# Kernel tuning notes

Measured on AMD Instinct MI355X. Metric: run time of the kernel, lower is better.

Reference implementation:

```python
"""Hybrid diffusion / flow-matching backbone step: parallel head groups per layer
(GQA attention with qk-RMSNorm and 2-D axial rotary | short gated conv | multi-scale
pooling), each branch SiLU-gated (Mamba-block style), one combined input projection,
one output projection, adaLN shift/scale/gate modulation, context as an un-noised prefix.

Inputs:
  x_prompt (BATCH, SEQ, D_MODEL)            context tokens of new requests (group i)
  x_sample (DEC_BATCH, DEC_SEQ, D_MODEL)    noisy latent grid tokens (group ii)
  cache_k  (DEC_BATCH, DEPTH, PAST_LEN, N_KV_HEADS, HEAD_DIM)  cached context keys (qk-normed, no rotary)
  cache_v  (DEC_BATCH, DEPTH, PAST_LEN, N_KV_HEADS, HEAD_DIM)  cached context values
  c        (DEC_BATCH, D_MODEL)             conditioning vector of latent requests
  c_ctx    (D_MODEL,)                       learned constant conditioning of context tokens
  weights (stacked over DEPTH)
Output tuple:
  (y_prompt (BATCH, SEQ, D_MODEL),
   y_sample (DEC_BATCH, DEC_SEQ, D_MODEL),
   new_k    (BATCH, DEPTH, SEQ, N_KV_HEADS, HEAD_DIM),
   new_v    (BATCH, DEPTH, SEQ, N_KV_HEADS, HEAD_DIM))
"""
import jax, jax.numpy as jnp
from jax import lax
import numpy as np

D_MODEL = 1024
BATCH = 16
SEQ = 256
DEPTH = 2
DEC_BATCH = 4
DEC_SEQ = 2048
PAST_LEN = 256

GRID_W = 64
N_HEADS = 8
N_KV_HEADS = 2
HEAD_DIM = D_MODEL // 16
ATTN_W = N_HEADS * HEAD_DIM
KV_W = N_KV_HEADS * HEAD_DIM
CONV_W = D_MODEL // 4
POOL_W = D_MODEL // 4
POOL_WINDOWS = (2, 4, 8, 16)
POOL_GROUP = POOL_W // len(POOL_WINDOWS)
MIX_W = ATTN_W + CONV_W + POOL_W
SPLIT_SIZES = (ATTN_W, KV_W, KV_W, ATTN_W, CONV_W, CONV_W, CONV_W, CONV_W, POOL_W, POOL_W)
IN_W = sum(SPLIT_SIZES)
SPLIT_IDX = [int(i) for i in np.cumsum(SPLIT_SIZES)[:-1]]
CONV_K = 3
ROPE_THETA = 10000.0
Q_BLOCK = 128
EPS = 1e-6


def _rmsnorm(x, g):
    xf = x.astype(jnp.float32)
    y = xf * lax.rsqrt(jnp.mean(xf * xf, axis=-1, keepdims=True) + EPS)
    return (y * g.astype(jnp.float32)).astype(x.dtype)


def _rope_angles(n):
    rows = n // GRID_W
    row = jnp.repeat(jnp.arange(rows), GRID_W).astype(jnp.float32)
    col = jnp.tile(jnp.arange(GRID_W), rows).astype(jnp.float32)
    half = HEAD_DIM // 2
    inv = 1.0 / (ROPE_THETA ** (jnp.arange(0, half, 2, dtype=jnp.float32) / half))
    return row[:, None] * inv, col[:, None] * inv


def _rot(x, ang):
    xf = x.astype(jnp.float32)
    x1, x2 = jnp.split(xf, 2, axis=-1)
    cs = jnp.cos(ang)[None, :, None, :]
    sn = jnp.sin(ang)[None, :, None, :]
    return jnp.concatenate([x1 * cs - x2 * sn, x2 * cs + x1 * sn], axis=-1).astype(x.dtype)


def _apply_rope(x, angs):
    half = HEAD_DIM // 2
    return jnp.concatenate([_rot(x[..., :half], angs[0]), _rot(x[..., half:], angs[1])], axis=-1)


def _attend(q, k, v):
    B, S, H, D = q.shape
    KV = k.shape[2]
    G = H // KV
    nb = S // Q_BLOCK
    qb = q.reshape(B, nb, Q_BLOCK, KV, G, D).transpose(1, 0, 2, 3, 4, 5)
    scale = HEAD_DIM ** -0.5

    def one(qblk):
        s = jnp.einsum('bqkgd,btkd->bkgqt', qblk, k).astype(jnp.float32) * scale
        p = jax.nn.softmax(s, axis=-1)
        return jnp.einsum('bkgqt,btkd->bqkgd', p.astype(v.dtype), v)

    o = lax.map(one, qb)
    return o.transpose(1, 0, 2, 3, 4, 5).reshape(B, S, H * D)


def _short_conv(x, w, b):
    n = x.shape[1]
    xp = jnp.pad(x, ((0, 0), (1, 1), (0, 0)))
    return xp[:, 0:n] * w[0] + xp[:, 1:n + 1] * w[1] + xp[:, 2:n + 2] * w[2] + b


def _pool_mix(u, w_pool, scale):
    n = u.shape[1]
    uf = u.astype(jnp.float32)
    cs = jnp.concatenate([jnp.zeros_like(uf[:, :1]), jnp.cumsum(uf, axis=1)], axis=1)
    t = jnp.arange(n)
    outs = []
    for gi, win in enumerate(POOL_WINDOWS):
        sl = slice(gi * POOL_GROUP, (gi + 1) * POOL_GROUP)
        lo = jnp.clip(t - win // 2, 0, n - 1)
        hi = jnp.clip(t - win // 2 + win - 1, 0, n - 1)
        cnt = (hi - lo + 1).astype(jnp.float32)
        d = (cs[:, hi + 1, sl] - cs[:, lo, sl]) / cnt[None, :, None] - uf[:, :, sl]
        outs.append(jnp.einsum('bnc,cd->bnd', d.astype(u.dtype), w_pool[gi]))
    return jnp.concatenate(outs, axis=-1) * scale


def _layer(x, mod, norm_g, w_in, q_g, k_g, conv_w, conv_b, pool_w, pool_scale, w_out,
           angs, ctx_k, ctx_v):
    B, n, _ = x.shape
    shift, scl, gate = jnp.split(mod, 3, axis=-1)
    xn = _rmsnorm(x, norm_g) * (1 + scl) + shift
    proj = xn @ w_in
    q, k, v, z_a, h_c, b_c, c_c, z_c, u_p, z_p = jnp.split(proj, SPLIT_IDX, axis=-1)
    q = _rmsnorm(q.reshape(B, n, N_HEADS, HEAD_DIM), q_g)
    k = _rmsnorm(k.reshape(B, n, N_KV_HEADS, HEAD_DIM), k_g)
    v = v.reshape(B, n, N_KV_HEADS, HEAD_DIM)
    if angs is None:
        k_all, v_all = k, v
    else:
        q = _apply_rope(q, angs)
        k_all = jnp.concatenate([_apply_rope(k, angs), ctx_k], axis=1)
        v_all = jnp.concatenate([v, ctx_v], axis=1)
    attn = _attend(q, k_all, v_all) * jax.nn.silu(z_a)
    conv = b_c * _short_conv(c_c * h_c, conv_w, conv_b) * jax.nn.silu(z_c)
    pool = _pool_mix(u_p, pool_w, pool_scale) * jax.nn.silu(z_p)
    out = jnp.concatenate([attn, conv, pool], axis=-1) @ w_out
    return x + gate * out, k, v


def setup_inputs(seed: int = 0) -> dict:
    key = jax.random.key(seed)
    ks = jax.random.split(key, 20)
    f32 = jnp.float32
    nrm = lambda k, shape, s: jax.random.normal(k, shape, f32) * s
    return {
        "x_prompt": nrm(ks[0], (BATCH, SEQ, D_MODEL), 1.0),
        "x_sample": nrm(ks[1], (DEC_BATCH, DEC_SEQ, D_MODEL), 1.0),
        "cache_k": nrm(ks[2], (DEC_BATCH, DEPTH, PAST_LEN, N_KV_HEADS, HEAD_DIM), 1.0),
        "cache_v": nrm(ks[3], (DEC_BATCH, DEPTH, PAST_LEN, N_KV_HEADS, HEAD_DIM), 1.0),
        "c": nrm(ks[4], (DEC_BATCH, D_MODEL), 1.0),
        "c_ctx": nrm(ks[5], (D_MODEL,), 1.0),
        "norm_g": 1.0 + nrm(ks[6], (DEPTH, D_MODEL), 0.05),
        "w_ada": nrm(ks[7], (DEPTH, D_MODEL, 3 * D_MODEL), 0.5 * D_MODEL ** -0.5),
        "b_ada": nrm(ks[8], (DEPTH, 3 * D_MODEL), 0.02),
        "w_in": nrm(ks[9], (DEPTH, D_MODEL, IN_W), D_MODEL ** -0.5),
        "q_norm_g": 1.0 + nrm(ks[10], (DEPTH, HEAD_DIM), 0.05),
        "k_norm_g": 1.0 + nrm(ks[11], (DEPTH, HEAD_DIM), 0.05),
        "conv_w": nrm(ks[12], (DEPTH, CONV_K, CONV_W), CONV_K ** -0.5),
        "conv_b": nrm(ks[13], (DEPTH, CONV_W), 0.02),
        "pool_w": nrm(ks[14], (DEPTH, len(POOL_WINDOWS), POOL_GROUP, POOL_GROUP), POOL_GROUP ** -0.5),
        "pool_scale": 1.0 + nrm(ks[15], (DEPTH, POOL_W), 0.1),
        "w_out": nrm(ks[16], (DEPTH, MIX_W, D_MODEL), MIX_W ** -0.5),
        "final_g": 1.0 + nrm(ks[17], (D_MODEL,), 0.05),
    }


def reference(x_prompt, x_sample, cache_k, cache_v, c, c_ctx, norm_g, w_ada, b_ada, w_in,
              q_norm_g, k_norm_g, conv_w, conv_b, pool_w, pool_scale, w_out, final_g):
    h = x_prompt
    new_ks, new_vs = [], []
    for l in range(DEPTH):
        mod = (jax.nn.silu(c_ctx) @ w_ada[l] + b_ada[l])[None, None, :]
        h, k_l, v_l = _layer(h, mod, norm_g[l], w_in[l], q_norm_g[l], k_norm_g[l], conv_w[l],
                             conv_b[l], pool_w[l], pool_scale[l], w_out[l], None, None, None)
        new_ks.append(k_l)
        new_vs.append(v_l)
    y_prompt = _rmsnorm(h, final_g)
    new_k = jnp.stack(new_ks, axis=1)
    new_v = jnp.stack(new_vs, axis=1)

    angs = _rope_angles(x_sample.shape[1])
    z = x_sample
    for l in range(DEPTH):
        mod = (jax.nn.silu(c) @ w_ada[l] + b_ada[l])[:, None, :]
        z, _, _ = _layer(z, mod, norm_g[l], w_in[l], q_norm_g[l], k_norm_g[l], conv_w[l],
                         conv_b[l], pool_w[l], pool_scale[l], w_out[l], angs,
                         cache_k[:, l], cache_v[:, l])
    y_sample = _rmsnorm(z, final_g)
    return (y_prompt, y_sample, new_k, new_v)
```

## Files before the change

kernel.hip:

```cpp
#include <hip/hip_runtime.h>
#include <hip/hip_cooperative_groups.h>
#include <cstdint>
#include <cstdio>
namespace cg = cooperative_groups;

#define LAS __attribute__((address_space(3)))
typedef unsigned short bf16_t;
typedef short bf16x8 __attribute__((ext_vector_type(8)));
typedef short s16x4 __attribute__((ext_vector_type(4)));
typedef float f32x4 __attribute__((ext_vector_type(4)));
typedef float f32x16 __attribute__((ext_vector_type(16)));
typedef unsigned u32x4 __attribute__((ext_vector_type(4)));
typedef unsigned u32x2 __attribute__((ext_vector_type(2)));

constexpr int NTOK = 12288, NCTX = 4096, DM = 1024, INW = 2816;
constexpr size_t OUT_NK = 12582912, OUT_NV = 13631488;
constexpr float EPSF = 1e-6f;
constexpr float QSCALE = 0.125f * 1.4426950408889634f;

struct Params {
    const float *x_prompt, *x_sample, *cache_k, *cache_v, *c, *c_ctx, *norm_g, *w_ada, *b_ada, *w_in, *q_g, *k_g, *conv_w, *conv_b,
        *pool_w, *pool_scale, *w_out, *final_g;
    float* out;
    unsigned* bar;
    float* modv;
    float* rope;
    bf16_t* WinT;
    bf16_t* WoutT;
    bf16_t* PoolT;
    bf16_t* kc;
    bf16_t* vc;
    float* h;
    bf16_t* xn;
    bf16_t* proj;
    bf16_t* mix;
    int use_cg;
    int pad;
};

__device__ __forceinline__ unsigned pk_bf16(float lo, float hi) {
    unsigned r;
    asm("v_cvt_pk_bf16_f32 %0, %1, %2" : "=v"(r) : "v"(lo), "v"(hi));
    return r;
}
__device__ __forceinline__ float bf_lo(unsigned u) { return __uint_as_float(u << 16); }
__device__ __forceinline__ float bf_hi(unsigned u) { return __uint_as_float(u & 0xffff0000u); }
__device__ __forceinline__ float silu_f(float z) { return z / (1.0f + __expf(-z)); }
__device__ __forceinline__ float max3_f(float a, float b, float c) { float r; asm("v_max3_f32 %0, %1, %2, %3" : "=v"(r) : "v"(a), "v"(b), "v"(c)); return r; }
__device__ __forceinline__ int otid() { int t = threadIdx.x; asm volatile("" : "+v"(t)); return t; }

#define XB_TMO 128
#define XB_XCNT(j) (256 + 64 * (j))
#define XB_XSUB(j) (1280 + 64 * (j))
#define XB_XGEN(j) (2304 + 64 * (j))
#define XB_TOP 3328
#define XB_TOPGEN 3392
#define XCD_BAR_WORDS 3456
#define XB_SPIN_CAP (1u << 20)

__device__ __forceinline__ unsigned xb_ld(unsigned* p) { return __hip_atomic_load(p, __ATOMIC_RELAXED, __HIP_MEMORY_SCOPE_AGENT); }
__device__ __forceinline__ unsigned xb_add(unsigned* p, unsigned v) { return __hip_atomic_fetch_add(p, v, __ATOMIC_RELAXED, __HIP_MEMORY_SCOPE_AGENT); }
__device__ __forceinline__ unsigned xb_xcc_id() { return (unsigned)__builtin_amdgcn_s_getreg((3 << 11) | 20) & 0xFu; }
#define XB_SPIN(cond, bar)                                                   \
    do {                                                                     \
        unsigned _sp = 0;                                                    \
        while (cond) {                                                       \
            __builtin_amdgcn_s_sleep(1);                                     \
            if ((++_sp & 255u) == 0u) {                                      \
                if (xb_ld(&(bar)[XB_TMO])) break;                            \
                if (_sp > XB_SPIN_CAP) { atomicAdd(&(bar)[XB_TMO], 1u); break; } \
            }                                                                \
        }                                                                    \
    } while (0)

struct XcdBarrier {
    unsigned* bar;
    unsigned x;
    volatile LAS unsigned* st;
};

__device__ __forceinline__ XcdBarrier xcd_barrier_post(unsigned* bar, volatile LAS unsigned* st) {
    XcdBarrier b;
    b.bar = bar;
    b.x = xb_xcc_id();
    b.st = st;
    if (threadIdx.x == 0) (void)xb_add(&bar[XB_XCNT(b.x)], 1u);
    return b;
}
__device__ __forceinline__ void xcd_barrier_complete(unsigned* bar, unsigned x, unsigned& nloc, unsigned& nx) {
    const unsigned G = gridDim.x * gridDim.y * gridDim.z;
    unsigned sum, cnt, mine, sp = 0u;
    for (;;) {
        sum = 0u; cnt = 0u; mine = 0u;
#pragma unroll
        for (unsigned j = 0; j < 16; ++j) {
            const unsigned c = xb_ld(&bar[XB_XCNT(j)]);
            sum += c; cnt += (c > 0u) ? 1u : 0u; mine = (j == x) ? c : mine;
        }
        if (sum == G) break;
        __builtin_amdgcn_s_sleep(1);
        if ((++sp & 255u) == 0u) {
            if (xb_ld(&bar[XB_TMO])) break;
            if (sp > XB_SPIN_CAP) { atomicAdd(&bar[XB_TMO], 1u); break; }
        }
    }
    nloc = mine > 0u ? mine : 1u;
    nx = cnt > 0u ? cnt : 1u;
}
__device__ __forceinline__ void xcd_barrier(const XcdBarrier& b) {
    asm volatile("s_waitcnt vmcnt(0)" ::: "memory");
    __syncthreads();
    if (threadIdx.x == 0) {
        unsigned* bar = b.bar;
        __builtin_amdgcn_s_waitcnt(0);
        unsigned nloc = b.st[0], nx = b.st[1];
        if (nloc == 0u) { xcd_barrier_complete(bar, b.x, nloc, nx); b.st[0] = nloc; b.st[1] = nx; }
        const unsigned old = xb_add(&bar[XB_XSUB(b.x)], 1u);
        const unsigned gen = old / nloc;
        if (old + 1u == (gen + 1u) * nloc) {
            __builtin_amdgcn_fence(__ATOMIC_RELEASE, "agent");
            asm volatile("s_waitcnt vmcnt(0)" ::: "memory");
            const unsigned og = xb_add(&bar[XB_TOP], 1u);
            const unsigned tg = og / nx;
            if (og + 1u == (tg + 1u) * nx) xb_add(&bar[XB_TOPGEN], 1u);
            else XB_SPIN(xb_ld(&bar[XB_TOPGEN]) == tg, bar);
            __builtin_amdgcn_fence(__ATOMIC_ACQUIRE, "agent");
            xb_add(&bar[XB_XGEN(b.x)], 1u);
            asm volatile("s_waitcnt vmcnt(0)" ::: "memory");
        } else {
            XB_SPIN(xb_ld(&bar[XB_XGEN(b.x)]) == gen, bar);
            __builtin_amdgcn_fence(__ATOMIC_ACQUIRE, "agent");
            asm volatile("s_waitcnt vmcnt(0)" ::: "memory");
        }
    }
    __syncthreads();
}

__device__ __forceinline__ void prep_mod_item(const Params& p, int item, unsigned char* smem) {
    const int tid = otid();
    float* sc = (float*)smem;
    float* red = (float*)(smem + 20480);
    const int l = item / 96, j0 = (item % 96) * 32;
    for (int idx = tid; idx < 5120; idx += 256) {
        const int v = idx >> 10, k = idx & 1023;
        const float cv = (v == 0) ? p.c_ctx[k] : p.c[(v - 1) * 1024 + k];
        sc[idx] = cv / (1.0f + expf(-cv));
    }
    __syncthreads();
    const int cgp = tid & 7, kg = tid >> 3;
    float acc[5][4];
#pragma unroll
    for (int v = 0; v < 5; ++v)
#pragma unroll
        for (int e = 0; e < 4; ++e) acc[v][e] = 0.f;
    const float* wp = p.w_ada + (size_t)l * 1024 * 3072 + j0 + cgp * 4;
#pragma unroll 8
    for (int kk = 0; kk < 32; ++kk) {
        const int k = kk * 32 + kg;
        const f32x4 w = *(const f32x4*)(wp + (size_t)k * 3072);
#pragma unroll
        for (int v = 0; v < 5; ++v) {
            const float s = sc[v * 1024 + k];
#pragma unroll
            for (int e = 0; e < 4; ++e) acc[v][e] += s * w[e];
        }
    }
#pragma unroll
    for (int v = 0; v < 5; ++v)
#pragma unroll
        for (int e = 0; e < 4; ++e) red[kg * 160 + v * 32 + cgp * 4 + e] = acc[v][e];
    __syncthreads();
    if (tid < 160) {
        float s = 0.f;
        for (int g = 0; g < 32; ++g) s += red[g * 160 + tid];
        const int v = tid >> 5, cc = tid & 31;
        p.modv[(size_t)(l * 5 + v) * 3072 + j0 + cc] = s + p.b_ada[l * 3072 + j0 + cc];
    }
    __syncthreads();
}

__device__ __forceinline__ void prep_transpose_tile(const float* src, bf16_t* dst, int N, int k0, int n0, unsigned char* smem) {
    const int tid = otid();
    bf16_t* T = (bf16_t*)smem;
    {
        const int row = tid >> 2, seg = tid & 3;
        const float* s = src + (size_t)(k0 + row) * N + n0 + seg * 16;
        f32x4 v[4];
#pragma unroll
        for (int i = 0; i < 4; ++i) v[i] = *(const f32x4*)(s + i * 4);
#pragma unroll
        for (int i = 0; i < 4; ++i)
#pragma unroll
            for (int e = 0; e < 4; ++e) {
                const unsigned u = pk_bf16(v[i][e], 0.f);
                T[(seg * 16 + i * 4 + e) * 72 + row] = (bf16_t)(u & 0xffffu);
            }
    }
    __syncthreads();
    {
        const int n = tid >> 2, seg = tid & 3;
        const u32x4 a = *(const u32x4*)(T + n * 72 + seg * 16);
        const u32x4 b = *(const u32x4*)(T + n * 72 + seg * 16 + 8);
        bf16_t* d = dst + (size_t)(n0 + n) * 1024 + k0 + seg * 16;
        *(u32x4*)d = a;
        *(u32x4*)(d + 8) = b;
    }
    __syncthreads();
}

__device__ __forceinline__ void phase_prep(const Params& p, unsigned char* smem) {
    const int NMOD = 192, NTI = 2 * 16 * 44, NTO = 2 * 16 * 16;
    for (int it = blockIdx.x; it < NMOD + NTI + NTO; it += gridDim.x) {
        if (it < NMOD) {
            prep_mod_item(p, it, smem);
        } else if (it < NMOD + NTI) {
            const int t = it - NMOD, l = t / 704, r = t % 704, kt = r / 44, nt = r % 44;
            prep_transpose_tile(p.w_in + (size_t)l * 1024 * INW, p.WinT + (size_t)l * INW * 1024, INW, kt * 64, nt * 64, smem);
        } else {
            const int t = it - NMOD - NTI, l = t / 256, r = t % 256, kt = r / 16, nt = r % 16;
            prep_transpose_tile(p.w_out + (size_t)l * 1024 * 1024, p.WoutT + (size_t)l * 1024 * 1024, 1024, kt * 64, nt * 64, smem);
        }
    }
    const int gsz = gridDim.x * 256;
    for (int i = blockIdx.x * 256 + otid(); i < 558080; i += gsz) {
        if (i < 524288) {
            const int which = i >> 18, j = i & 262143;
            const int d = j & 63, t = (j >> 6) & 255, kvh = (j >> 14) & 1, bl = j >> 15;
            const size_t si = ((size_t)(bl * 256 + t) * 2 + kvh) * 64 + d;
            const float v = which ? p.cache_v[si] : p.cache_k[si];
            (which ? p.vc : p.kc)[j] = (bf16_t)(pk_bf16(v, 0.f) & 0xffffu);
        } else if (i < 524288 + 32768) {
            const int j = i - 524288;
            const int cc = j & 63, d = (j >> 6) & 63, lg = j >> 12;
            const float v = p.pool_w[((size_t)lg * 64 + cc) * 64 + d];
            p.PoolT[j] = (bf16_t)(pk_bf16(v, 0.f) & 0xffffu);
        } else {
            const int j = i - 524288 - 32768;
            const int a = j & 15, r = j >> 4;
            const float inv = 1.0f / powf(10000.0f, (float)(2 * a) / 32.0f);
            const float ang = (float)r * inv;
            const float kf = rintf(ang * 0.15915494309189535f);
            float rr = fmaf(-kf, 6.2831854820251465f, ang);
            rr = fmaf(-kf, -1.7484555e-7f, rr);
            p.rope[j] = cosf(rr);
            p.rope[1024 + j] = sinf(rr);
        }
    }
}

__device__ __forceinline__ float wave_sum(float v) {
#pragma unroll
    for (int o = 32; o >= 1; o >>= 1) v += __shfl_xor(v, o);
    return v;
}

__device__ __forceinline__ void phase_xn(const Params& p, int layer) {
    const int tid = otid(), lane = tid & 63, wave = tid >> 6;
    for (int tok = blockIdx.x * 4 + wave; tok < NTOK; tok += gridDim.x * 4) {
        const float* src = layer == 0 ? (tok < NCTX ? p.x_prompt + (size_t)tok * DM : p.x_sample + (size_t)(tok - NCTX) * DM) : p.h + (size_t)tok * DM;
        const int v = tok < NCTX ? 0 : 1 + ((tok - NCTX) >> 11);
        const float* mv = p.modv + (size_t)(layer * 5 + v) * 3072;
        f32x4 x[4];
        float ss = 0.f;
#pragma unroll
        for (int i = 0; i < 4; ++i) {
            x[i] = *(const f32x4*)(src + i * 256 + lane * 4);
            ss += x[i][0] * x[i][0] + x[i][1] * x[i][1] + x[i][2] * x[i][2] + x[i][3] * x[i][3];
        }
        ss = wave_sum(ss);
        const float rstd = rsqrtf(ss * (1.0f / 1024.0f) + EPSF);
#pragma unroll
        for (int i = 0; i < 4; ++i) {
            const int k = i * 256 + lane * 4;
            const f32x4 g = *(const f32x4*)(p.norm_g + layer * 1024 + k);
            const f32x4 sh = *(const f32x4*)(mv + k);
            const f32x4 sc = *(const f32x4*)(mv + 1024 + k);
            float o[4];
#pragma unroll
            for (int e = 0; e < 4; ++e) o[e] = x[i][e] * rstd * g[e] * (1.0f + sc[e]) + sh[e];
            u32x2 w;
            w.x = pk_bf16(o[0], o[1]);
            w.y = pk_bf16(o[2], o[3]);
            *(u32x2*)(p.xn + (size_t)tok * DM + k) = w;
        }
    }
}

__device__ __forceinline__ void phase_final(const Params& p) {
    const int tid = otid(), lane = tid & 63, wave = tid >> 6;
    for (int tok = blockIdx.x * 4 + wave; tok < NTOK; tok += gridDim.x * 4) {
        float* row = p.out + (size_t)tok * DM;
        f32x4 x[4];
        float ss = 0.f;
#pragma unroll
        for (int i = 0; i < 4; ++i) {
            x[i] = *(const f32x4*)(row + i * 256 + lane * 4);
            ss += x[i][0] * x[i][0] + x[i][1] * x[i][1] + x[i][2] * x[i][2] + x[i][3] * x[i][3];
        }
        ss = wave_sum(ss);
        const float rstd = rsqrtf(ss * (1.0f / 1024.0f) + EPSF);
#pragma unroll
        for (int i = 0; i < 4; ++i) {
            const int k = i * 256 + lane * 4;
            const f32x4 g = *(const f32x4*)(p.final_g + k);
            f32x4 o;
#pragma unroll
            for (int e = 0; e < 4; ++e) o[e] = x[i][e] * rstd * g[e];
            *(f32x4*)(row + k) = o;
        }
    }
}

template <int MODE, int MI>
__device__ __forceinline__ void gemm_epilogue(const Params& p, int layer, int mw, int nw, f32x4 (&acc)[MI][4], int fr, int fq) {
    if (MODE == 0) {
        const bool ctx = mw < NCTX;
        if (nw < 640) {
            const bool isq = nw < 512;
            const float* gp = (isq ? p.q_g : p.k_g) + layer * 64;
            f32x4 gv[4];
#pragma unroll
            for (int ni = 0; ni < 4; ++ni) gv[ni] = *(const f32x4*)(gp + ni * 16 + fq * 4);
#pragma unroll
            for (int mi = 0; mi < MI; ++mi) {
                const int tok = mw + mi * 16 + fr;
                float ss = 0.f;
#pragma unroll
                for (int ni = 0; ni < 4; ++ni)
#pragma unroll
                    for (int e = 0; e < 4; ++e) ss += acc[mi][ni][e] * acc[mi][ni][e];
                ss += __shfl_xor(ss, 16);
                ss += __shfl_xor(ss, 32);
                const float rstd = rsqrtf(ss * (1.0f / 64.0f) + EPSF);
                f32x4 val[4];
#pragma unroll
                for (int ni = 0; ni < 4; ++ni) val[ni] = acc[mi][ni] * rstd * gv[ni];
                if (!isq && ctx) {
                    float* nk = p.out + OUT_NK + ((size_t)((tok >> 8) * 2 + layer) * 256 + (tok & 255)) * 128 + (nw - 512) + fq * 4;
#pragma unroll
                    for (int ni = 0; ni < 4; ++ni) *(f32x4*)(nk + ni * 16) = val[ni];
                }
                if (!ctx) {
                    const int pos = (tok - NCTX) & 2047, prow = pos >> 6, pcol = pos & 63;
                    const f32x4 cr = *(const f32x4*)(p.rope + prow * 16 + fq * 4), sr = *(const f32x4*)(p.rope + 1024 + prow * 16 + fq * 4);
                    const f32x4 cc = *(const f32x4*)(p.rope + pcol * 16 + fq * 4), sn = *(const f32x4*)(p.rope + 1024 + pcol * 16 + fq * 4);
                    const f32x4 a0 = val[0], a1 = val[1], a2 = val[2], a3 = val[3];
                    val[0] = a0 * cr - a1 * sr;
                    val[1] = a1 * cr + a0 * sr;
                    val[2] = a2 * cc - a3 * sn;
                    val[3] = a3 * cc + a2 * sn;
                }
                if (isq) {
#pragma unroll
                    for (int ni = 0; ni < 4; ++ni) val[ni] = val[ni] * QSCALE;
                }
                bf16_t* pr = p.proj + (size_t)tok * INW + nw + fq * 4;
#pragma unroll
                for (int ni = 0; ni < 4; ++ni) {
                    u32x2 w;
                    w.x = pk_bf16(val[ni][0], val[ni][1]);
                    w.y = pk_bf16(val[ni][2], val[ni][3]);
                    *(u32x2*)(pr + ni * 16) = w;
                }
            }
        } else {
            const bool isv = nw < 768;
#pragma unroll
            for (int mi = 0; mi < MI; ++mi) {
                const int tok = mw + mi * 16 + fr;
                bf16_t* pr = p.proj + (size_t)tok * INW + nw + fq * 4;
#pragma unroll
                for (int ni = 0; ni < 4; ++ni) {
                    u32x2 w;
                    w.x = pk_bf16(acc[mi][ni][0], acc[mi][ni][1]);
                    w.y = pk_bf16(acc[mi][ni][2], acc[mi][ni][3]);
                    *(u32x2*)(pr + ni * 16) = w;
                }
                if (isv && ctx) {
                    float* nv = p.out + OUT_NV + ((size_t)((tok >> 8) * 2 + layer) * 256 + (tok & 255)) * 128 + (nw - 640) + fq * 4;
#pragma unroll
                    for (int ni = 0; ni < 4; ++ni) *(f32x4*)(nv + ni * 16) = acc[mi][ni];
                }
            }
        }
    } else {
        const int v = mw < NCTX ? 0 : 1 + ((mw - NCTX) >> 11);
        const float* gate = p.modv + (size_t)(layer * 5 + v) * 3072 + 2048 + nw + fq * 4;
        f32x4 gt[4];
#pragma unroll
        for (int ni = 0; ni < 4; ++ni) gt[ni] = *(const f32x4*)(gate + ni * 16);
#pragma unroll
        for (int mi = 0; mi < MI; ++mi) {
            const int tok = mw + mi * 16 + fr;
            const float* ho = (layer == 0 ? (tok < NCTX ? p.x_prompt + (size_t)tok * DM : p.x_sample + (size_t)(tok - NCTX) * DM) : p.h + (size_t)tok * DM) + nw + fq * 4;
            float* hn = (layer == 0 ? p.h : p.out) + (size_t)tok * DM + nw + fq * 4;
#pragma unroll
            for (int ni = 0; ni < 4; ++ni) {
                const f32x4 o = *(const f32x4*)(ho + ni * 16);
                *(f32x4*)(hn + ni * 16) = o + gt[ni] * acc[mi][ni];
            }
        }
    }
}

template <int MODE>
__device__ __forceinline__ void gemm_tile(const Params& p, int layer, int mt, int nt, unsigned char* smem) {
    const int tid = otid(), lane = tid & 63, wave = tid >> 6, wm = wave >> 1, wn = wave & 1;
    const int fr = lane & 15, fq = lane >> 4;
    const int m0 = mt * 128, n0 = nt * 128;
    const bf16_t* A = (MODE == 0 ? p.xn : p.mix) + (size_t)m0 * 1024;
    const bf16_t* B = (MODE == 0 ? p.WinT + (size_t)layer * INW * 1024 : p.WoutT + (size_t)layer * 1024 * 1024) + (size_t)n0 * 1024;
    f32x4 acc[4][4];
#pragma unroll
    for (int i = 0; i < 4; ++i)
#pragma unroll
        for (int j = 0; j < 4; ++j) acc[i][j] = (f32x4){0.f, 0.f, 0.f, 0.f};

    const int srow = tid >> 3, scc = tid & 7;
    const bf16_t* ag = A + (size_t)srow * 1024 + scc * 8;
    const bf16_t* bg = B + (size_t)srow * 1024 + scc * 8;
    const int wofs = srow * 128 + ((scc ^ (srow & 7)) * 16);
    u32x4 raA[4], rbA[4], raB[4], rbB[4];
    auto gload = [&](int kt, u32x4* ra, u32x4* rb) {
#pragma unroll
        for (int i = 0; i < 4; ++i) {
            ra[i] = *(const u32x4*)(ag + (size_t)i * 32 * 1024 + kt * 64);
            rb[i] = *(const u32x4*)(bg + (size_t)i * 32 * 1024 + kt * 64);
        }
    };
    auto swrite = [&](int buf, const u32x4* ra, const u32x4* rb) {
        unsigned char* Aw = smem + buf * 32768;
#pragma unroll
        for (int i = 0; i < 4; ++i) {
            *(u32x4*)(Aw + wofs + i * 4096) = ra[i];
            *(u32x4*)(Aw + 16384 + wofs + i * 4096) = rb[i];
        }
    };
    gload(0, raA, rbA);
    gload(1, raB, rbB);
    swrite(0, raA, rbA);
    __syncthreads();
    const int aro = (wm * 64 + fr) * 128, bro = (wn * 64 + fr) * 128, sw = fr & 7;
    auto step = [&](int kt, u32x4* la, u32x4* lb, const u32x4* wa, const u32x4* wb) {
        const unsigned char* As = smem + (kt & 1) * 32768;
        const unsigned char* Bs = As + 16384;
        bf16x8 af[2][4], bf[2][4];
#pragma unroll
        for (int kk = 0; kk < 2; ++kk) {
            const int co = ((kk * 4 + fq) ^ sw) * 16;
#pragma unroll
            for (int i = 0; i < 4; ++i) {
                af[kk][i] = *(const bf16x8*)(As + aro + i * 2048 + co);
                bf[kk][i] = *(const bf16x8*)(Bs + bro + i * 2048 + co);
            }
        }
        if (kt + 2 < 16) gload(kt + 2, la, lb);
        __builtin_amdgcn_sched_barrier(0);
#pragma unroll
        for (int mi = 0; mi < 4; ++mi)
#pragma unroll
            for (int ni = 0; ni < 4; ++ni) acc[mi][ni] = __builtin_amdgcn_mfma_f32_16x16x32_bf16(bf[0][ni], af[0][mi], acc[mi][ni], 0, 0, 0);
        __builtin_amdgcn_sched_barrier(0);
        if (kt + 1 < 16) swrite((kt + 1) & 1, wa, wb);
        __builtin_amdgcn_sched_barrier(0);
#pragma unroll
        for (int mi = 0; mi < 4; ++mi)
#pragma unroll
            for (int ni = 0; ni < 4; ++ni) acc[mi][ni] = __builtin_amdgcn_mfma_f32_16x16x32_bf16(bf[1][ni], af[1][mi], acc[mi][ni], 0, 0, 0);
        __syncthreads();
    };
    for (int kt = 0; kt < 16; kt += 2) {
        step(kt, raA, rbA, raB, rbB);
        step(kt + 1, raB, rbB, raA, rbA);
    }

    gemm_epilogue<MODE, 4>(p, layer, m0 + wm * 64, n0 + wn * 64, acc, fr, fq);
}

template <int MODE>
__device__ __forceinline__ void gemm_tile256(const Params& p, int layer, int mt, int nt, unsigned char* smem) {
    const int tid = otid(), lane = tid & 63, wave = tid >> 6, wm = wave >> 1, wn = wave & 1;
    const int fr = lane & 15, fq = lane >> 4;
    const int m0 = mt * 256, n0 = nt * 128;
    const bf16_t* A = (MODE == 0 ? p.xn : p.mix) + (size_t)m0 * 1024;
    const bf16_t* B = (MODE == 0 ? p.WinT + (size_t)layer * INW * 1024 : p.WoutT + (size_t)layer * 1024 * 1024) + (size_t)n0 * 1024;
    f32x4 acc[8][4];
#pragma unroll
    for (int i = 0; i < 8; ++i)
#pragma unroll
        for (int j = 0; j < 4; ++j) acc[i][j] = (f32x4){0.f, 0.f, 0.f, 0.f};
    const int srow = tid >> 2, scc = tid & 3;
    const bf16_t* ag = A + (size_t)srow * 1024 + scc * 8;
    const bf16_t* bg = B + (size_t)srow * 1024 + scc * 8;
    const int wofs = srow * 64 + ((scc ^ ((4 - ((srow >> 2) & 3)) & 3)) * 16);
    u32x4 raA[4], rbA[2], raB[4], rbB[2];
    auto gload = [&](int kt, u32x4* ra, u32x4* rb) {
#pragma unroll
        for (int i = 0; i < 4; ++i) ra[i] = *(const u32x4*)(ag + (size_t)i * 64 * 1024 + kt * 32);
#pragma unroll
        for (int i = 0; i < 2; ++i) rb[i] = *(const u32x4*)(bg + (size_t)i * 64 * 1024 + kt * 32);
    };
    auto swrite = [&](int buf, const u32x4* ra, const u32x4* rb) {
        unsigned char* Aw = smem + buf * 24576;
#pragma unroll
        for (int i = 0; i < 4; ++i) *(u32x4*)(Aw + wofs + i * 4096) = ra[i];
#pragma unroll
        for (int i = 0; i < 2; ++i) *(u32x4*)(Aw + 16384 + wofs + i * 4096) = rb[i];
    };
    gload(0, raA, rbA);
    gload(1, raB, rbB);
    swrite(0, raA, rbA);
    __syncthreads();
    const int co = (fq ^ ((4 - ((fr >> 2) & 3)) & 3)) * 16;
    const int aro = (wm * 128 + fr) * 64 + co, bro = (wn * 64 + fr) * 64 + co;
    auto step = [&](int kt, u32x4* la, u32x4* lb, const u32x4* wa, const u32x4* wb) {
        const unsigned char* As = smem + (kt & 1) * 24576;
        const unsigned char* Bs = As + 16384;
        bf16x8 af[8], bf[4];
#pragma unroll
        for (int i = 0; i < 4; ++i) bf[i] = *(const bf16x8*)(Bs + bro + i * 1024);
#pragma unroll
        for (int i = 0; i < 8; ++i) af[i] = *(const bf16x8*)(As + aro + i * 1024);
        if (kt + 2 < 32) gload(kt + 2, la, lb);
        __builtin_amdgcn_sched_barrier(0);
#pragma unroll
        for (int mi = 0; mi < 4; ++mi)
#pragma unroll
            for (int ni = 0; ni < 4; ++ni) acc[mi][ni] = __builtin_amdgcn_mfma_f32_16x16x32_bf16(bf[ni], af[mi], acc[mi][ni], 0, 0, 0);
        __builtin_amdgcn_sched_barrier(0);
        if (kt + 1 < 32) swrite((kt + 1) & 1, wa, wb);
        __builtin_amdgcn_sched_barrier(0);
#pragma unroll
        for (int mi = 4; mi < 8; ++mi)
#pragma unroll
            for (int ni = 0; ni < 4; ++ni) acc[mi][ni] = __builtin_amdgcn_mfma_f32_16x16x32_bf16(bf[ni], af[mi], acc[mi][ni], 0, 0, 0);
        __syncthreads();
    };
    for (int kt = 0; kt < 32; kt += 2) {
        step(kt, raA, rbA, raB, rbB);
        step(kt + 1, raB, rbB, raA, rbA);
    }
    gemm_epilogue<MODE, 8>(p, layer, m0 + wm * 128, n0 + wn * 64, acc, fr, fq);
}

template <int MODE>
__device__ __forceinline__ void phase_gemm(const Params& p, int layer, unsigned char* smem) {
    const int NT = MODE == 0 ? 22 : 8;
    const int total = 96 * NT;
    if (gridDim.x == 512) {
        const int xcd = blockIdx.x & 7, slot = blockIdx.x >> 3;
        if (MODE == 0) {
            for (int idx = slot; idx < 128; idx += 64) gemm_tile256<MODE>(p, layer, xcd * 6 + idx % 6, idx / 6, smem);
            if (slot < 8) gemm_tile<MODE>(p, layer, (xcd * 6 + 2 + (slot >> 1)) * 2 + (slot & 1), 21, smem);
        } else {
            if (slot < 32) gemm_tile256<MODE>(p, layer, xcd * 6 + slot % 6, slot / 6, smem);
            else {
                const int d = 32 + ((slot - 32) >> 1);
                gemm_tile<MODE>(p, layer, (xcd * 6 + d % 6) * 2 + (slot & 1), d / 6, smem);
            }
        }
    } else {
        for (int t = blockIdx.x; t < total; t += gridDim.x) gemm_tile<MODE>(p, layer, t / NT, t % NT, smem);
    }
}

template <int VAR>
__device__ __forceinline__ void attn_unit(const Params& p, int layer, int unit, unsigned char* smem) {
    const int tid = otid(), lane = tid & 63, wave = tid >> 6;
    const int r31 = lane & 31, hh = lane >> 5;
    int b, head, qblk, tokbase, nself, ntiles;
    if (unit < 512) { b = unit >> 7; head = (unit >> 4) & 7; qblk = unit & 15; tokbase = NCTX + b * 2048; nself = 2048; ntiles = 36; }
    else { const int u = unit - 512; b = u >> 4; head = (u >> 1) & 7; qblk = u & 1; tokbase = b * 256; nself = 256; ntiles = 4; }
    const int kvh = head >> 2;
    const int qtok = tokbase + qblk * 128 + wave * 32 + r31;
    bf16x8 qf[4];
    {
        const bf16_t* qp = p.proj + (size_t)qtok * INW + head * 64 + hh * 8;
#pragma unroll
        for (int ks = 0; ks < 4; ++ks) qf[ks] = *(const bf16x8*)(qp + ks * 16);
    }
    const bf16_t* kself = p.proj + (size_t)tokbase * INW + 512 + kvh * 64;
    const bf16_t* vself = p.proj + (size_t)tokbase * INW + 640 + kvh * 64;
    const bf16_t* kcache = p.kc + (size_t)((b * 2 + layer) * 2 + kvh) * 256 * 64;
    const bf16_t* vcache = p.vc + (size_t)((b * 2 + layer) * 2 + kvh) * 256 * 64;
    const int srow = tid >> 3, scc = tid & 7;
    const int kwo = srow * 128 + ((scc ^ ((srow >> 1) & 7)) * 16);
    const int vwo = srow * 128 + ((scc ^ (((srow >> 1) & 1) << 2)) * 16);
    u32x4 rkA[2], rvA[2], rkB[2], rvB[2];
    auto gload = [&](int j, u32x4* rk, u32x4* rv) {
        const int key0 = j * 64;
#pragma unroll
        for (int i = 0; i < 2; ++i) {
            const int row = srow + 32 * i;
            if (key0 < nself) {
                rk[i] = *(const u32x4*)(kself + (size_t)(key0 + row) * INW + scc * 8);
                rv[i] = *(const u32x4*)(vself + (size_t)(key0 + row) * INW + scc * 8);
            } else {
                rk[i] = *(const u32x4*)(kcache + (size_t)(key0 - nself + row) * 64 + scc * 8);
                rv[i] = *(const u32x4*)(vcache + (size_t)(key0 - nself + row) * 64 + scc * 8);
            }
        }
    };
    auto swrite = [&](int buf, const u32x4* rk, const u32x4* rv) {
        unsigned char* kb = smem + buf * 16384;
        unsigned char* vb = kb + 8192;
#pragma unroll
        for (int i = 0; i < 2; ++i) {
            *(u32x4*)(kb + kwo + i * 32 * 128) = rk[i];
            *(u32x4*)(vb + vwo + i * 32 * 128) = rv[i];
        }
    };
    f32x16 o[2];
#pragma unroll
    for (int i = 0; i < 16; ++i) { o[0][i] = 0.f; o[1][i] = 0.f; }
    float mrun = 0.f, mmax = -1e30f, lrun = 0.f;
    f32x16 negm, zero16;
#pragma unroll
    for (int i = 0; i < 16; ++i) { negm[i] = 0.f; zero16[i] = 0.f; }
    bool shifted = false;
    gload(0, rkA, rvA);
    swrite(0, rkA, rvA);
    if (ntiles > 1) gload(1, rkB, rvB);
    __syncthreads();
    const int kro = r31 * 128, ksw = (r31 >> 1) & 7;
    const int vq = 4 * hh + ((lane & 15) >> 2);
    const int vsw = ((vq >> 1) & 1) << 2;
    const int vcl = ((lane >> 4) & 1) * 2 + ((lane & 3) >> 1);
    const int vro0 = vq * 128 + (((0 * 4 + vcl) ^ vsw) * 16) + (lane & 1) * 8;
    const int vro1 = vq * 128 + (((1 * 4 + vcl) ^ vsw) * 16) + (lane & 1) * 8;
    auto step = [&](int j, u32x4* lk, u32x4* lv, const u32x4* wk, const u32x4* wv) {
        const unsigned char* kb = smem + (j & 1) * 16384;
        const unsigned char* vb = kb + 8192;
        bf16x8 kf[2][4];
#pragma unroll
        for (int sb = 0; sb < 2; ++sb)
#pragma unroll
            for (int ks = 0; ks < 4; ++ks) kf[sb][ks] = *(const bf16x8*)(kb + sb * 4096 + kro + (((ks * 2 + hh) ^ ksw) * 16));
        if (VAR != 1 && j + 2 < ntiles) gload(j + 2, lk, lv);
        __builtin_amdgcn_sched_barrier(0);
        f32x16 s[2];
#pragma unroll
        for (int ks = 0; ks < 4; ++ks)
#pragma unroll
            for (int sb = 0; sb < 2; ++sb) {
                if (ks == 0) {
                    if (shifted) s[sb] = __builtin_amdgcn_mfma_f32_32x32x16_bf16(kf[sb][ks], qf[ks], negm, 0, 0, 0);
                    else s[sb] = __builtin_amdgcn_mfma_f32_32x32x16_bf16(kf[sb][ks], qf[ks], zero16, 0, 0, 0);
                } else s[sb] = __builtin_amdgcn_mfma_f32_32x32x16_bf16(kf[sb][ks], qf[ks], s[sb], 0, 0, 0);
            }
        __builtin_amdgcn_sched_barrier(0);
        bf16x8 vf[2][2][2];
#pragma unroll
        for (int sb = 0; sb < 2; ++sb)
#pragma unroll
            for (int s2 = 0; s2 < 2; ++s2)
#pragma unroll
                for (int dt = 0; dt < 2; ++dt) {
                    const LAS unsigned char* va = (const LAS unsigned char*)(vb) + (sb * 32 + s2 * 16) * 128 + (dt ? vro1 : vro0);
                    const s16x4 a0 = __builtin_amdgcn_ds_read_tr16_b64_v4i16((LAS s16x4*)(va));
                    const s16x4 a1 = __builtin_amdgcn_ds_read_tr16_b64_v4i16((LAS s16x4*)(va + 8 * 128));
                    vf[sb][s2][dt] = (bf16x8){a0[0], a0[1], a0[2], a0[3], a1[0], a1[1], a1[2], a1[3]};
                }
        __builtin_amdgcn_sched_barrier(0);
        float mloc = max3_f(s[0][0], s[1][0], s[0][1]);
        mloc = max3_f(mloc, s[1][1], s[0][2]);
#pragma unroll
        for (int i = 2; i < 16; ++i) mloc = max3_f(mloc, s[1][i], s[0][(i + 1) & 15]);
        float lsum = 0.f;
#pragma unroll
        for (int sb = 0; sb < 2; ++sb)
#pragma unroll
            for (int i = 0; i < 16; ++i) { if (VAR != 2) { s[sb][i] = __builtin_amdgcn_exp2f(s[sb][i]); lsum += s[sb][i]; } }
        lrun += lsum;
        bf16x8 pf[2][2];
#pragma unroll
        for (int sb = 0; sb < 2; ++sb)
#pragma unroll
            for (int s2 = 0; s2 < 2; ++s2) {
                u32x4 pw;
                pw.x = pk_bf16(s[sb][s2 * 8 + 0], s[sb][s2 * 8 + 1]);
                pw.y = pk_bf16(s[sb][s2 * 8 + 2], s[sb][s2 * 8 + 3]);
                pw.z = pk_bf16(s[sb][s2 * 8 + 4], s[sb][s2 * 8 + 5]);
                pw.w = pk_bf16(s[sb][s2 * 8 + 6], s[sb][s2 * 8 + 7]);
                pf[sb][s2] = __builtin_bit_cast(bf16x8, pw);
            }
        __builtin_amdgcn_sched_barrier(0);
#pragma unroll
        for (int sb = 0; sb < 2; ++sb)
#pragma unroll
            for (int s2 = 0; s2 < 2; ++s2)
#pragma unroll
                for (int dt = 0; dt < 2; ++dt) o[dt] = __builtin_amdgcn_mfma_f32_32x32x16_bf16(vf[sb][s2][dt], pf[sb][s2], o[dt], 0, 0, 0);
        __builtin_amdgcn_sched_barrier(0);
        mloc = fmaxf(mloc, __shfl_xor(mloc, 32));
        mmax = fmaxf(mmax, mrun + mloc);
        if (__builtin_expect(__any(fabsf(mmax - mrun) > 40.0f), 0)) {
            asm volatile("" ::: "memory");
            const float alpha = __builtin_amdgcn_exp2f(mrun - mmax);
            mrun = mmax;
            lrun *= alpha;
            shifted = true;
#pragma unroll
            for (int i = 0; i < 16; ++i) { o[0][i] *= alpha; o[1][i] *= alpha; negm[i] = -mrun; }
        }
        if (VAR != 1 && j + 1 < ntiles) swrite((j + 1) & 1, wk, wv);
        __syncthreads();
    };
    for (int j = 0; j < ntiles; j += 2) {
        step(j, rkA, rvA, rkB, rvB);
        step(j + 1, rkB, rvB, rkA, rvA);
    }
    const float ltot = lrun + __shfl_xor(lrun, 32);
    const float inv = 1.0f / ltot;
    const bf16_t* zp = p.proj + (size_t)qtok * INW + 768 + head * 64;
    bf16_t* mp = (VAR == 0 ? p.mix : p.xn) + (size_t)qtok * DM + head * 64;
#pragma unroll
    for (int dt = 0; dt < 2; ++dt)
#pragma unroll
        for (int rq = 0; rq < 4; ++rq) {
            const int d0 = dt * 32 + 8 * rq + 4 * hh;
            const u32x2 zz = *(const u32x2*)(zp + d0);
            const float z0 = bf_lo(zz.x), z1 = bf_hi(zz.x), z2 = bf_lo(zz.y), z3 = bf_hi(zz.y);
            u32x2 w;
            w.x = pk_bf16(o[dt][rq * 4 + 0] * inv * silu_f(z0), o[dt][rq * 4 + 1] * inv * silu_f(z1));
            w.y = pk_bf16(o[dt][rq * 4 + 2] * inv * silu_f(z2), o[dt][rq * 4 + 3] * inv * silu_f(z3));
            *(u32x2*)(mp + d0) = w;
        }
}

__device__ __forceinline__ void unpack8(const u32x4 u, float* f) {
    f[0] = bf_lo(u.x); f[1] = bf_hi(u.x); f[2] = bf_lo(u.y); f[3] = bf_hi(u.y);
    f[4] = bf_lo(u.z); f[5] = bf_hi(u.z); f[6] = bf_lo(u.w); f[7] = bf_hi(u.w);
}

__device__ __forceinline__ void pool_item(const Params& p, int layer, int pi, unsigned char* smem) {
    const int tid = otid(), lane = tid & 63, gi = tid >> 6;
    const int fr = lane & 15, fq = lane >> 4;
    const int T0 = pi * 64;
    int seqstart, seqlen;
    if (T0 < NCTX) { seqstart = T0 & ~255; seqlen = 256; } else { seqstart = NCTX + ((T0 - NCTX) & ~2047); seqlen = 2048; }
    const int toff = T0 - seqstart;
    for (int e = tid; e < 79 * 32; e += 256) {
        const int r = e >> 5, c = e & 31;
        const int s = toff - 8 + r;
        if (s >= 0 && s < seqlen) *(u32x4*)(smem + r * 528 + c * 16) = *(const u32x4*)(p.proj + (size_t)(seqstart + s) * INW + 2304 + c * 8);
    }
    __syncthreads();
    const int win = 2 << gi, half = win >> 1;
    bf16x8 wf[4][2];
    {
        const bf16_t* wp = p.PoolT + (size_t)((layer * 4 + gi) * 64) * 64;
#pragma unroll
        for (int ni = 0; ni < 4; ++ni)
#pragma unroll
            for (int kk = 0; kk < 2; ++kk) wf[ni][kk] = *(const bf16x8*)(wp + (ni * 16 + fr) * 64 + kk * 32 + fq * 8);
    }
#pragma unroll 1
    for (int mi = 0; mi < 4; ++mi) {
        f32x4 acc[4];
#pragma unroll
        for (int j = 0; j < 4; ++j) acc[j] = (f32x4){0.f, 0.f, 0.f, 0.f};
        const int tt = mi * 16 + fr;
        const int ts = toff + tt;
        int lo = ts - half, hi = ts - half + win - 1;
        lo = lo < 0 ? 0 : lo;
        hi = hi > seqlen - 1 ? seqlen - 1 : hi;
        const float rc = 1.0f / (float)(hi - lo + 1);
        const int r0 = lo - toff + 8, r1 = hi - toff + 8, rs = tt + 8;
#pragma unroll
        for (int kk = 0; kk < 2; ++kk) {
            const int co = (gi * 64 + kk * 32 + fq * 8) * 2;
            float sum[8];
#pragma unroll
            for (int e = 0; e < 8; ++e) sum[e] = 0.f;
            for (int r = r0; r <= r1; ++r) {
                float f[8];
                unpack8(*(const u32x4*)(smem + r * 528 + co), f);
#pragma unroll
                for (int e = 0; e < 8; ++e) sum[e] += f[e];
            }
            float us[8];
            unpack8(*(const u32x4*)(smem + rs * 528 + co), us);
            u32x4 dw;
            dw.x = pk_bf16(sum[0] * rc - us[0], sum[1] * rc - us[1]);
            dw.y = pk_bf16(sum[2] * rc - us[2], sum[3] * rc - us[3]);
            dw.z = pk_bf16(sum[4] * rc - us[4], sum[5] * rc - us[5]);
            dw.w = pk_bf16(sum[6] * rc - us[6], sum[7] * rc - us[7]);
            const bf16x8 df = __builtin_bit_cast(bf16x8, dw);
#pragma unroll
            for (int ni = 0; ni < 4; ++ni) acc[ni] = __builtin_amdgcn_mfma_f32_16x16x32_bf16(wf[ni][kk], df, acc[ni], 0, 0, 0);
        }
        const int tok = T0 + tt;
#pragma unroll
        for (int ni = 0; ni < 4; ++ni) {
            const int ch = gi * 64 + ni * 16 + fq * 4;
            const f32x4 ps = *(const f32x4*)(p.pool_scale + layer * 256 + ch);
            const u32x2 zz = *(const u32x2*)(p.proj + (size_t)tok * INW + 2560 + ch);
            u32x2 w;
            w.x = pk_bf16(acc[ni][0] * ps[0] * silu_f(bf_lo(zz.x)), acc[ni][1] * ps[1] * silu_f(bf_hi(zz.x)));
            w.y = pk_bf16(acc[ni][2] * ps[2] * silu_f(bf_lo(zz.y)), acc[ni][3] * ps[3] * silu_f(bf_hi(zz.y)));
            *(u32x2*)(p.mix + (size_t)tok * DM + 768 + ch) = w;
        }
    }
    __syncthreads();
}

__device__ __forceinline__ void conv_item(const Params& p, int layer, int ci) {
    const int tid = otid();
    const int ch = (tid & 31) * 8, tg = tid >> 5;
    const int T0 = ci * 64 + tg * 8;
    int seqstart, seqlen;
    if (T0 < NCTX) { seqstart = T0 & ~255; seqlen = 256; } else { seqstart = NCTX + ((T0 - NCTX) & ~2047); seqlen = 2048; }
    const int seqend = seqstart + seqlen;
    float w0[8], w1[8], w2[8], bb[8];
    {
        const float* cw = p.conv_w + (size_t)layer * 768 + ch;
#pragma unroll
        for (int e = 0; e < 8; ++e) { w0[e] = cw[e]; w1[e] = cw[256 + e]; w2[e] = cw[512 + e]; bb[e] = p.conv_b[layer * 256 + ch + e]; }
    }
    auto ldx = [&](int tok, float* x) {
        if (tok >= seqstart && tok < seqend) {
            float hc[8], cc[8];
            unpack8(*(const u32x4*)(p.proj + (size_t)tok * INW + 1280 + ch), hc);
            unpack8(*(const u32x4*)(p.proj + (size_t)tok * INW + 1792 + ch), cc);
#pragma unroll
            for (int e = 0; e < 8; ++e) x[e] = hc[e] * cc[e];
        } else {
#pragma unroll
            for (int e = 0; e < 8; ++e) x[e] = 0.f;
        }
    };
    float xm[8], x0[8], xp[8];
    ldx(T0 - 1, xm);
    ldx(T0, x0);
    for (int t = 0; t < 8; ++t) {
        const int tok = T0 + t;
        ldx(tok + 1, xp);
        float bc[8], zc[8], o[8];
        unpack8(*(const u32x4*)(p.proj + (size_t)tok * INW + 1536 + ch), bc);
        unpack8(*(const u32x4*)(p.proj + (size_t)tok * INW + 2048 + ch), zc);
#pragma unroll
        for (int e = 0; e < 8; ++e) {
            const float y = xm[e] * w0[e] + x0[e] * w1[e] + xp[e] * w2[e] + bb[e];
            o[e] = bc[e] * y * silu_f(zc[e]);
        }
        u32x4 w;
        w.x = pk_bf16(o[0], o[1]); w.y = pk_bf16(o[2], o[3]); w.z = pk_bf16(o[4], o[5]); w.w = pk_bf16(o[6], o[7]);
        *(u32x4*)(p.mix + (size_t)tok * DM + 512 + ch) = w;
#pragma unroll
        for (int e = 0; e < 8; ++e) { xm[e] = x0[e]; x0[e] = xp[e]; }
    }
}

__device__ __forceinline__ void phase_mixer(const Params& p, int layer, unsigned char* smem) {
    for (int it = blockIdx.x; it < 768 + 192 + 192; it += gridDim.x) {
        if (it < 768) {
            attn_unit<0>(p, layer, it, smem);
        }
        else if (it < 960) pool_item(p, layer, it - 768, smem);
        else conv_item(p, layer, it - 960);
    }
}

__global__ void __launch_bounds__(256, 2) mega(Params p, int lo, int hi) {
    __shared__ __attribute__((aligned(16))) unsigned char smem[65536];
    __shared__ uint4 xbw;
    if (p.use_cg) cg::this_grid().sync();
    if (threadIdx.x == 0) xbw = make_uint4(0u, 0u, 0u, 0u);
    __syncthreads();
    XcdBarrier xb = xcd_barrier_post(p.bar, (volatile LAS unsigned*)&xbw);
    for (int ph = lo; ph < hi; ++ph) {
        if (ph > lo) xcd_barrier(xb);
        if (ph == 0) phase_prep(p, smem);
        else if (ph == 9) phase_final(p);
        else {
            const int layer = (ph - 1) >> 2, ty = (ph - 1) & 3;
            if (ty == 0) phase_xn(p, layer);
            else if (ty == 1) phase_gemm<0>(p, layer, smem);
            else if (ty == 2) phase_mixer(p, layer, smem);
            else phase_gemm<1>(p, layer, smem);
        }
    }
}

#ifndef MK_MULTI
#define MK_MULTI 0
#endif

extern "C" void kernel_launch(void* const* d_in, const int* in_sizes, int n_in, void* d_out, int out_size, void* d_ws, size_t ws_size,
                              hipStream_t stream) {
    static int grid_blocks = 0;
    if (!grid_blocks) {
        int dev = 0, cus = 0, per_cu = 0;
        hipGetDevice(&dev);
        hipDeviceGetAttribute(&cus, hipDeviceAttributeMultiprocessorCount, dev);
        hipOccupancyMaxActiveBlocksPerMultiprocessor(&per_cu, mega, 256, 0);
        if (per_cu > 2) per_cu = 2;
        if (per_cu < 1) per_cu = 1;
        grid_blocks = cus * per_cu;
    }
    Params p{};
    const float* const* in = (const float* const*)d_in;
    p.x_prompt = in[0]; p.x_sample = in[1]; p.cache_k = in[2]; p.cache_v = in[3]; p.c = in[4]; p.c_ctx = in[5]; p.norm_g = in[6];
    p.w_ada = in[7]; p.b_ada = in[8]; p.w_in = in[9]; p.q_g = in[10]; p.k_g = in[11]; p.conv_w = in[12]; p.conv_b = in[13];
    p.pool_w = in[14]; p.pool_scale = in[15]; p.w_out = in[16]; p.final_g = in[17];
    p.out = (float*)d_out;
    unsigned char* ws = (unsigned char*)d_ws;
    size_t off = 0;
    auto take = [&](size_t bytes) { unsigned char* r = ws + off; off += (bytes + 255) & ~(size_t)255; return r; };
    p.bar = (unsigned*)take(XCD_BAR_WORDS * 4);
    p.modv = (float*)take(2 * 5 * 3072 * 4);
    p.rope = (float*)take(2048 * 4);
    p.WinT = (bf16_t*)take((size_t)2 * INW * 1024 * 2);
    p.WoutT = (bf16_t*)take((size_t)2 * 1024 * 1024 * 2);
    p.PoolT = (bf16_t*)take(2 * 4 * 64 * 64 * 2);
    p.kc = (bf16_t*)take(262144 * 2);
    p.vc = (bf16_t*)take(262144 * 2);
    p.h = (float*)take((size_t)NTOK * DM * 4);
    p.xn = (bf16_t*)take((size_t)NTOK * DM * 2);
    p.proj = (bf16_t*)take((size_t)NTOK * INW * 2);
    p.mix = (bf16_t*)take((size_t)NTOK * DM * 2);
    p.use_cg = 0;
    p.pad = 0;
    hipMemsetAsync(p.bar, 0, XCD_BAR_WORDS * 4, stream);
#if MK_MULTI
    for (int ph = 0; ph < 10; ++ph) {
        int lo = ph, hi = ph + 1;
        void* args[] = {&p, &lo, &hi};
        hipError_t e = hipLaunchCooperativeKernel((void*)mega, dim3(grid_blocks), dim3(256), args, 0, stream);
        if (e != hipSuccess) fprintf(stderr, "launch failed: %s\n", hipGetErrorString(e));
    }
#else
    int lo = 0, hi = 10;
    void* args[] = {&p, &lo, &hi};
    hipError_t e = hipLaunchCooperativeKernel((void*)mega, dim3(grid_blocks), dim3(256), args, 0, stream);
    if (e != hipSuccess) fprintf(stderr, "cooperative launch failed: %s (grid %d)\n", hipGetErrorString(e), grid_blocks);
#endif
}
```

Measured before the change: 651.2 us.

## Use direct global-to-LDS DMA with triple buffering in 256-row GEMM tiles

Adds a GEMM tile variant that loads A and B K-slices straight into LDS with global_load_lds instead of staging them through registers. It uses a three-stage ring of LDS buffers with swizzled addressing and waitcnt-based synchronisation. The goal is to keep two loads in flight while MFMAs run, cutting register pressure and VGPR-to-LDS write traffic. Shared memory per block grows to 72 KB, which could reduce occupancy at two blocks per CU.

```diff
diff --git a/kernel.hip b/kernel.hip
--- a/kernel.hip
+++ b/kernel.hip
@@ -544,16 +544,77 @@
 }
 
 template <int MODE>
+__device__ __forceinline__ void gemm_tile256_dma(const Params& p, int layer, int mt, int nt, unsigned char* smem) {
+    const int tid = otid(), lane = tid & 63, wave = tid >> 6, wm = wave >> 1, wn = wave & 1;
+    const int fr = lane & 15, fq = lane >> 4;
+    const int m0 = mt * 256, n0 = nt * 128;
+    const bf16_t* A = (MODE == 0 ? p.xn : p.mix) + (size_t)m0 * 1024;
+    const bf16_t* B = (MODE == 0 ? p.WinT + (size_t)layer * INW * 1024 : p.WoutT + (size_t)layer * 1024 * 1024) + (size_t)n0 * 1024;
+    f32x4 acc[8][4];
+#pragma unroll
+    for (int i = 0; i < 8; ++i)
+#pragma unroll
+        for (int j = 0; j < 4; ++j) acc[i][j] = (f32x4){0.f, 0.f, 0.f, 0.f};
+    const int lrow = lane >> 2, lc = (lane & 3) ^ ((4 - ((lane >> 4) & 3)) & 3);
+    const bf16_t* agp = A + (size_t)(wave * 64 + lrow) * 1024 + lc * 8;
+    const bf16_t* bgp = B + (size_t)(wave * 32 + lrow) * 1024 + lc * 8;
+    LAS unsigned char* lbase = (LAS unsigned char*)smem;
+    const int la_off = wave * 4096 + lane * 16, lb_off = 16384 + wave * 2048 + lane * 16;
+    auto dma = [&](int kt, int stage) {
+        LAS unsigned char* sb = lbase + stage * 24576;
+#pragma unroll
+        for (int i = 0; i < 4; ++i)
+            __builtin_amdgcn_global_load_lds((const void*)(agp + (size_t)i * 16 * 1024 + kt * 32), (LAS void*)(sb + la_off + i * 1024), 16, 0, 0);
+#pragma unroll
+        for (int i = 0; i < 2; ++i)
+            __builtin_amdgcn_global_load_lds((const void*)(bgp + (size_t)i * 16 * 1024 + kt * 32), (LAS void*)(sb + lb_off + i * 1024), 16, 0, 0);
+    };
+    dma(0, 0);
+    dma(1, 1);
+    asm volatile("s_waitcnt vmcnt(6)" ::: "memory");
+    __builtin_amdgcn_s_barrier();
+    const int co = (fq ^ ((4 - ((fr >> 2) & 3)) & 3)) * 16;
+    const int aro = (wm * 128 + fr) * 64 + co, bro = 16384 + (wn * 64 + fr) * 64 + co;
+    int st = 0, st2 = 2;
+    const unsigned lds0 = (unsigned)(uintptr_t)lbase;
+#pragma unroll 1
+    for (int kt = 0; kt < 32; ++kt) {
+        const unsigned sa = lds0 + st * 24576 + aro, sbb = lds0 + st * 24576 + bro;
+        bf16x8 af[8], bf[4];
+#define FRAG_RD(dst, addr, OFF) asm volatile("ds_read_b128 %0, %1 offset:" #OFF : "=v"(dst) : "v"(addr))
+        FRAG_RD(bf[0], sbb, 0); FRAG_RD(bf[1], sbb, 1024); FRAG_RD(bf[2], sbb, 2048); FRAG_RD(bf[3], sbb, 3072);
+        FRAG_RD(af[0], sa, 0); FRAG_RD(af[1], sa, 1024); FRAG_RD(af[2], sa, 2048); FRAG_RD(af[3], sa, 3072);
+        FRAG_RD(af[4], sa, 4096); FRAG_RD(af[5], sa, 5120); FRAG_RD(af[6], sa, 6144); FRAG_RD(af[7], sa, 7168);
+#undef FRAG_RD
+        asm volatile("s_waitcnt lgkmcnt(0)" ::: "memory");
+        __builtin_amdgcn_sched_barrier(0);
+        if (kt + 2 < 32) dma(kt + 2, st2);
+        __builtin_amdgcn_sched_barrier(0);
+#pragma unroll
+        for (int mi = 0; mi < 8; ++mi)
+#pragma unroll
+            for (int ni = 0; ni < 4; ++ni) acc[mi][ni] = __builtin_amdgcn_mfma_f32_16x16x32_bf16(bf[ni], af[mi], acc[mi][ni], 0, 0, 0);
+        __builtin_amdgcn_sched_barrier(0);
+        if (kt + 2 < 32) asm volatile("s_waitcnt vmcnt(6)" ::: "memory");
+        else asm volatile("s_waitcnt vmcnt(0)" ::: "memory");
+        __builtin_amdgcn_s_barrier();
+        st = st == 2 ? 0 : st + 1;
+        st2 = st2 == 2 ? 0 : st2 + 1;
+    }
+    gemm_epilogue<MODE, 8>(p, layer, m0 + wm * 128, n0 + wn * 64, acc, fr, fq);
+}
+
+template <int MODE>
 __device__ __forceinline__ void phase_gemm(const Params& p, int layer, unsigned char* smem) {
     const int NT = MODE == 0 ? 22 : 8;
     const int total = 96 * NT;
     if (gridDim.x == 512) {
         const int xcd = blockIdx.x & 7, slot = blockIdx.x >> 3;
         if (MODE == 0) {
-            for (int idx = slot; idx < 128; idx += 64) gemm_tile256<MODE>(p, layer, xcd * 6 + idx % 6, idx / 6, smem);
+            for (int idx = slot; idx < 128; idx += 64) gemm_tile256_dma<MODE>(p, layer, xcd * 6 + idx % 6, idx / 6, smem);
             if (slot < 8) gemm_tile<MODE>(p, layer, (xcd * 6 + 2 + (slot >> 1)) * 2 + (slot & 1), 21, smem);
         } else {
-            if (slot < 32) gemm_tile256<MODE>(p, layer, xcd * 6 + slot % 6, slot / 6, smem);
+            if (slot < 32) gemm_tile256_dma<MODE>(p, layer, xcd * 6 + slot % 6, slot / 6, smem);
             else {
                 const int d = 32 + ((slot - 32) >> 1);
                 gemm_tile<MODE>(p, layer, (xcd * 6 + d % 6) * 2 + (slot & 1), d / 6, smem);
@@ -863,7 +924,7 @@
 }
 
 __global__ void __launch_bounds__(256, 2) mega(Params p, int lo, int hi) {
-    __shared__ __attribute__((aligned(16))) unsigned char smem[65536];
+    __shared__ __attribute__((aligned(16))) unsigned char smem[73728];
     __shared__ uint4 xbw;
     if (p.use_cg) cg::this_grid().sync();
     if (threadIdx.x == 0) xbw = make_uint4(0u, 0u, 0u, 0u);
```

Measured after the change: 640.7 us. Within noise of the previous version (-1.6%).
